# Performance work log

Hardware: AMD Instinct MI355X
Metric: run time of the kernel (lower is better)

## Reference

```python
"""Hybrid decoder layer: parallel head groups (sliding-window GQA with attention sinks || chunkwise retention),
then cross-attention into memory tokens, then a PEER product-key expert FFN, pre-RMSNorm residual trunk.

Inputs:  x (BATCH, SEQ, D_MODEL) f32, mem (BATCH, MEM_LEN, D_MODEL) f32, positions (BATCH, SEQ) int32,
         plus per-layer parameters stacked along a leading DEPTH axis.
Output:  (BATCH, SEQ, D_MODEL) final-RMSNorm-ed residual stream.
"""
import jax, jax.numpy as jnp
from jax import lax

D_MODEL = 2048
BATCH = 8
SEQ = 2048
DEPTH = 1

MEM_LEN = 256
EPS = 1e-6
GN_EPS = 1e-5
ROPE_THETA = 10000.0
HEAD_DIM = 64
ATT_Q_HEADS = 16
ATT_KV_HEADS = 2
ATT_WIDTH = ATT_Q_HEADS * HEAD_DIM
WINDOW = 128
BLOCK = 128
RET_HEADS = 4
RET_HEAD_DIM = 256
RET_WIDTH = RET_HEADS * RET_HEAD_DIM
RET_CHUNK = 128
MIX_WIDTH = ATT_WIDTH + RET_WIDTH
ATT_KV_WIDTH = ATT_KV_HEADS * HEAD_DIM
IN_COLS = ATT_WIDTH + 2 * ATT_KV_WIDTH + 4 * RET_WIDTH
XATT_HEADS = 4
XATT_HEAD_DIM = 128
XATT_WIDTH = XATT_HEADS * XATT_HEAD_DIM
PEER_HEADS = 8
PEER_N_KEYS = 128
PEER_N_EXPERTS = PEER_N_KEYS * PEER_N_KEYS
PEER_QUERY_DIM = 256
PEER_HALF_DIM = PEER_QUERY_DIM // 2
PEER_TOPK = 16
PEER_TOKEN_BLOCK = 128


def rmsnorm(x, g):
    xf = x.astype(jnp.float32)
    y = xf * lax.rsqrt(jnp.mean(xf * xf, axis=-1, keepdims=True) + EPS)
    return (y * g.astype(jnp.float32)).astype(x.dtype)


def rope(x, positions):
    dh = x.shape[-1]
    inv_freq = ROPE_THETA ** (-jnp.arange(0, dh, 2, dtype=jnp.float32) / dh)
    ang = positions.astype(jnp.float32)[..., None] * inv_freq
    cos = jnp.cos(ang)[:, :, None, :]
    sin = jnp.sin(ang)[:, :, None, :]
    xf = x.astype(jnp.float32)
    x1, x2 = xf[..., : dh // 2], xf[..., dh // 2:]
    out = jnp.concatenate([x1 * cos - x2 * sin, x2 * cos + x1 * sin], axis=-1)
    return out.astype(x.dtype)


def sliding_window_attention(q, k, v, sinks):
    B, S = q.shape[0], q.shape[1]
    nb = S // BLOCK
    G = ATT_Q_HEADS // ATT_KV_HEADS
    qb = q.reshape(B, nb, BLOCK, ATT_KV_HEADS, G, HEAD_DIM)
    kb = k.reshape(B, nb, BLOCK, ATT_KV_HEADS, HEAD_DIM)
    vb = v.reshape(B, nb, BLOCK, ATT_KV_HEADS, HEAD_DIM)
    pad = ((0, 0), (1, 0), (0, 0), (0, 0), (0, 0))
    kk = jnp.concatenate([jnp.pad(kb, pad)[:, :-1], kb], axis=2)
    vv = jnp.concatenate([jnp.pad(vb, pad)[:, :-1], vb], axis=2)
    scores = jnp.einsum('bnqhgd,bnkhd->bnhgqk', qb, kk).astype(jnp.float32) * (HEAD_DIM ** -0.5)
    qi = jnp.arange(BLOCK)[:, None] + BLOCK
    ki = jnp.arange(2 * BLOCK)[None, :]
    band = (qi - ki >= 0) & (qi - ki < WINDOW)
    blk = jnp.arange(nb)[:, None, None]
    valid = band[None] & ((blk > 0) | (ki[None] >= BLOCK))
    scores = jnp.where(valid[None, :, None, None], scores, -jnp.inf)
    sink = sinks.astype(jnp.float32).reshape(ATT_KV_HEADS, G)[None, None, :, :, None, None]
    sink = jnp.broadcast_to(sink, scores.shape[:-1] + (1,))
    probs = jax.nn.softmax(jnp.concatenate([scores, sink], axis=-1), axis=-1)[..., :-1]
    out = jnp.einsum('bnhgqk,bnkhd->bnqhgd', probs.astype(v.dtype), vv)
    return out.reshape(B, S, ATT_Q_HEADS, HEAD_DIM)


def retention(q, k, v):
    B, S = q.shape[0], q.shape[1]
    C = RET_CHUNK
    nc = S // C
    qc = q.astype(jnp.float32).reshape(B, nc, C, RET_HEADS, RET_HEAD_DIM)
    kc = k.astype(jnp.float32).reshape(B, nc, C, RET_HEADS, RET_HEAD_DIM) * (RET_HEAD_DIM ** -0.5)
    vc = v.astype(jnp.float32).reshape(B, nc, C, RET_HEADS, RET_HEAD_DIM)
    log_gamma = jnp.log1p(-jnp.exp2(-5.0 - jnp.arange(RET_HEADS, dtype=jnp.float32)))
    idx = jnp.arange(C, dtype=jnp.float32)
    diff = idx[:, None] - idx[None, :]
    decay = jnp.where(diff[None] >= 0, jnp.exp(jnp.maximum(diff, 0.0)[None] * log_gamma[:, None, None]), 0.0)
    inner = jnp.einsum('bnihd,bnjhd->bnhij', qc, kc) * decay[None, None]
    inner_out = jnp.einsum('bnhij,bnjhe->bnihe', inner, vc)
    zeta = jnp.exp((C - 1 - idx)[None, :] * log_gamma[:, None])
    xi = jnp.exp((idx + 1)[None, :] * log_gamma[:, None])
    kv = jnp.einsum('bnjhd,hj,bnjhe->bnhde', kc, zeta, vc)
    chunk_decay = jnp.exp(C * log_gamma)[None, :, None, None]

    def step(state, kv_n):
        return state * chunk_decay + kv_n, state

    init = jnp.zeros((B, RET_HEADS, RET_HEAD_DIM, RET_HEAD_DIM), jnp.float32)
    _, states = lax.scan(step, init, jnp.moveaxis(kv, 1, 0))
    states = jnp.moveaxis(states, 0, 1)
    cross = jnp.einsum('bnihd,hi,bnhde->bnihe', qc, xi, states)
    return (inner_out + cross).reshape(B, S, RET_HEADS, RET_HEAD_DIM)


def hybrid_mixer(xn, positions, w_in, sinks, att_gain, ret_gain, w_out):
    B, S, _ = xn.shape
    dt = xn.dtype
    h = xn @ w_in
    splits = [ATT_WIDTH, ATT_WIDTH + ATT_KV_WIDTH, ATT_WIDTH + 2 * ATT_KV_WIDTH]
    base = ATT_WIDTH + 2 * ATT_KV_WIDTH
    splits += [base + RET_WIDTH, base + 2 * RET_WIDTH, base + 3 * RET_WIDTH]
    qa, ka, va, qr, kr, vr, gr = jnp.split(h, splits, axis=-1)
    qa = rope(qa.reshape(B, S, ATT_Q_HEADS, HEAD_DIM), positions)
    ka = rope(ka.reshape(B, S, ATT_KV_HEADS, HEAD_DIM), positions)
    va = va.reshape(B, S, ATT_KV_HEADS, HEAD_DIM)
    oa = sliding_window_attention(qa, ka, va, sinks).astype(jnp.float32)
    oa = oa * lax.rsqrt(jnp.mean(oa * oa, axis=-1, keepdims=True) + EPS)
    oa = oa.reshape(B, S, ATT_WIDTH) * att_gain.astype(jnp.float32)
    qr = rope(qr.reshape(B, S, RET_HEADS, RET_HEAD_DIM), positions)
    kr = rope(kr.reshape(B, S, RET_HEADS, RET_HEAD_DIM), positions)
    vr = vr.reshape(B, S, RET_HEADS, RET_HEAD_DIM)
    orr = retention(qr, kr, vr)
    mu = jnp.mean(orr, axis=-1, keepdims=True)
    var = jnp.mean(jnp.square(orr - mu), axis=-1, keepdims=True)
    orr = ((orr - mu) * lax.rsqrt(var + GN_EPS)).reshape(B, S, RET_WIDTH) * ret_gain.astype(jnp.float32)
    orr = orr * jax.nn.silu(gr.astype(jnp.float32))
    y = jnp.concatenate([oa, orr], axis=-1).astype(dt)
    return y @ w_out


def memory_cross_attention(xn, memn, w_xq, w_xk, w_xv, w_xo):
    B, S, _ = xn.shape
    M = memn.shape[1]
    q = (xn @ w_xq).reshape(B, S, XATT_HEADS, XATT_HEAD_DIM)
    k = (memn @ w_xk).reshape(B, M, XATT_HEADS, XATT_HEAD_DIM)
    v = (memn @ w_xv).reshape(B, M, XATT_HEADS, XATT_HEAD_DIM)
    s = jnp.einsum('bshd,bmhd->bhsm', q, k).astype(jnp.float32) * (XATT_HEAD_DIM ** -0.5)
    p = jax.nn.softmax(s, axis=-1).astype(v.dtype)
    o = jnp.einsum('bhsm,bmhd->bshd', p, v).reshape(B, S, XATT_WIDTH)
    return o @ w_xo


def peer_ffn(xn, w_pq, sub_keys, expert_u, expert_v):
    B, S, D = xn.shape
    T = B * S
    xt = xn.reshape(T, D)
    q = (xt @ w_pq).reshape(T, PEER_HEADS, 2, PEER_HALF_DIM)
    s = jnp.einsum('thpd,hpkd->thpk', q, sub_keys).astype(jnp.float32)
    s1, i1 = lax.top_k(s[:, :, 0], PEER_TOPK)
    s2, i2 = lax.top_k(s[:, :, 1], PEER_TOPK)
    cand_s = (s1[..., :, None] + s2[..., None, :]).reshape(T, PEER_HEADS, PEER_TOPK * PEER_TOPK)
    cand_i = (i1[..., :, None] * PEER_N_KEYS + i2[..., None, :]).reshape(T, PEER_HEADS, PEER_TOPK * PEER_TOPK)
    top_s, top_pos = lax.top_k(cand_s, PEER_TOPK)
    experts = jnp.take_along_axis(cand_i, top_pos, axis=-1)
    gates = jax.nn.softmax(top_s, axis=-1).astype(xn.dtype)
    nblk = T // PEER_TOKEN_BLOCK
    hk = PEER_HEADS * PEER_TOPK

    def block(args):
        xb, eb, gb = args
        u = jnp.take(expert_u, eb, axis=0)
        act = jax.nn.gelu(jnp.einsum('tkd,td->tk', u, xb), approximate=False)
        v = jnp.take(expert_v, eb, axis=0)
        return jnp.einsum('tk,tkd->td', gb * act, v)

    y = lax.map(block, (xt.reshape(nblk, PEER_TOKEN_BLOCK, D),
                        experts.reshape(nblk, PEER_TOKEN_BLOCK, hk),
                        gates.reshape(nblk, PEER_TOKEN_BLOCK, hk)))
    return y.reshape(B, S, D)


def setup_inputs(seed: int = 0) -> dict:
    key = jax.random.key(seed)
    ks = jax.random.split(key, 24)
    nrm = jax.random.normal
    f32 = jnp.float32

    def gain(k, n):
        return 1.0 + 0.02 * nrm(k, (DEPTH, n), f32)

    x = nrm(ks[0], (BATCH, SEQ, D_MODEL), f32)
    mem = nrm(ks[1], (BATCH, MEM_LEN, D_MODEL), f32)
    offsets = jax.random.randint(ks[2], (BATCH, 1), 0, 4096, dtype=jnp.int32)
    positions = offsets + jnp.arange(SEQ, dtype=jnp.int32)[None, :]
    return {
        "x": x,
        "mem": mem,
        "positions": positions,
        "mix_norm_gain": gain(ks[3], D_MODEL),
        "w_in": nrm(ks[4], (DEPTH, D_MODEL, IN_COLS), f32) * D_MODEL ** -0.5,
        "att_sinks": nrm(ks[5], (DEPTH, ATT_Q_HEADS), f32),
        "att_out_gain": gain(ks[6], ATT_WIDTH),
        "ret_out_gain": gain(ks[7], RET_WIDTH),
        "w_out": nrm(ks[8], (DEPTH, MIX_WIDTH, D_MODEL), f32) * MIX_WIDTH ** -0.5,
        "cross_norm_gain": gain(ks[9], D_MODEL),
        "mem_norm_gain": gain(ks[10], D_MODEL),
        "w_xq": nrm(ks[11], (DEPTH, D_MODEL, XATT_WIDTH), f32) * D_MODEL ** -0.5,
        "w_xk": nrm(ks[12], (DEPTH, D_MODEL, XATT_WIDTH), f32) * D_MODEL ** -0.5,
        "w_xv": nrm(ks[13], (DEPTH, D_MODEL, XATT_WIDTH), f32) * D_MODEL ** -0.5,
        "w_xo": nrm(ks[14], (DEPTH, XATT_WIDTH, D_MODEL), f32) * XATT_WIDTH ** -0.5,
        "ffn_norm_gain": gain(ks[15], D_MODEL),
        "w_peer_q": nrm(ks[16], (DEPTH, D_MODEL, PEER_HEADS * PEER_QUERY_DIM), f32) * D_MODEL ** -0.5,
        "peer_sub_keys": nrm(ks[17], (DEPTH, PEER_HEADS, 2, PEER_N_KEYS, PEER_HALF_DIM), f32) * PEER_HALF_DIM ** -0.5,
        "peer_u": nrm(ks[18], (DEPTH, PEER_N_EXPERTS, D_MODEL), f32) * D_MODEL ** -0.5,
        "peer_v": nrm(ks[19], (DEPTH, PEER_N_EXPERTS, D_MODEL), f32) * (PEER_HEADS * PEER_TOPK) ** -0.5,
        "final_norm_gain": 1.0 + 0.02 * nrm(ks[20], (D_MODEL,), f32),
    }


def reference(x, mem, positions, mix_norm_gain, w_in, att_sinks, att_out_gain, ret_out_gain, w_out,
              cross_norm_gain, mem_norm_gain, w_xq, w_xk, w_xv, w_xo, ffn_norm_gain,
              w_peer_q, peer_sub_keys, peer_u, peer_v, final_norm_gain):
    for l in range(DEPTH):
        x = x + hybrid_mixer(rmsnorm(x, mix_norm_gain[l]), positions, w_in[l], att_sinks[l],
                             att_out_gain[l], ret_out_gain[l], w_out[l])
        x = x + memory_cross_attention(rmsnorm(x, cross_norm_gain[l]), rmsnorm(mem, mem_norm_gain[l]),
                                       w_xq[l], w_xk[l], w_xv[l], w_xo[l])
        x = x + peer_ffn(rmsnorm(x, ffn_norm_gain[l]), w_peer_q[l], peer_sub_keys[l], peer_u[l], peer_v[l])
    return rmsnorm(x, final_norm_gain)
```

## Files before the change

### kernel.hip

```cpp
#include <hip/hip_runtime.h>
#include <cstdio>
#include <cstdint>
#include <cmath>
#ifndef WGM_P1
#define WGM_P1 4
#endif
#ifndef WGM_P3
#define WGM_P3 4
#endif
#ifndef WGM_P4
#define WGM_P4 4
#endif
#ifndef WGM_P6
#define WGM_P6 4
#endif
#ifndef WGM_P7
#define WGM_P7 4
#endif
namespace pg8 {
#define PG8_LAS __attribute__((address_space(3)))
typedef unsigned short bf16_t;
typedef short bf16x8 __attribute__((ext_vector_type(8)));
typedef float f32x4 __attribute__((ext_vector_type(4)));
typedef unsigned u32x4 __attribute__((ext_vector_type(4)));
// ... 675 lines not shown
            bitonic_fix16(A);
            merge16(A, 16); merge16(A, 32);
#pragma unroll
            for (int k = 0; k < 16; ++k) { if (p == 0) S1[k] = A[k]; else S2[k] = A[k]; }
        }
        float s1v[16], s2v[16];
#pragma unroll
        for (int k = 0; k < 16; ++k) { s1v[k] = mono_f(S1[k] & ~127); s2v[k] = mono_f(S2[k] & ~127); }
        int Mx[16];
#pragma unroll
        for (int k = 0; k < 16; ++k) Mx[k] = (int)0x80000000;
#define STAIR4(a0, b0, a1, b1, a2, b2, a3, b3) do { const float _c0 = s1v[a0] + s2v[b0], _c1 = s1v[a1] + s2v[b1], _c2 = s1v[a2] + s2v[b2], _c3 = s1v[a3] + s2v[b3]; \
        const float _m = (g == 0) ? _c0 : (g == 1) ? _c1 : (g == 2) ? _c2 : _c3; const int _cd = (g == 0) ? (255 - (16 * a0 + b0)) : (g == 1) ? (255 - (16 * a1 + b1)) : (g == 2) ? (255 - (16 * a2 + b2)) : (255 - (16 * a3 + b3)); \
        INS16(Mx, (mono_i(_m) & ~255) | _cd); } while (0)
#define STAIR2(a0, b0, a1, b1) do { const float _c0 = s1v[a0] + s2v[b0], _c1 = s1v[a1] + s2v[b1]; const float _m = (g == 0) ? _c0 : _c1; const int _cd = (g == 0) ? (255 - (16 * a0 + b0)) : (255 - (16 * a1 + b1)); \
        const int _key = (mono_i(_m) & ~255) | _cd; INS16(Mx, (g < 2) ? _key : (int)0x80000000); } while (0)
        STAIR4(0, 0, 0, 1, 0, 2, 0, 3);
        STAIR4(0, 4, 0, 5, 0, 6, 0, 7);
        STAIR4(0, 8, 0, 9, 0, 10, 0, 11);
        STAIR4(0, 12, 0, 13, 0, 14, 0, 15);
        STAIR4(1, 0, 1, 1, 1, 2, 1, 3);
        STAIR4(1, 4, 1, 5, 1, 6, 1, 7);
        STAIR4(2, 0, 2, 1, 2, 2, 2, 3);
        STAIR4(2, 4, 3, 0, 3, 1, 3, 2);
        STAIR4(3, 3, 4, 0, 4, 1, 4, 2);
        STAIR4(5, 0, 5, 1, 6, 0, 6, 1);
        STAIR4(7, 0, 7, 1, 8, 0, 9, 0);
        STAIR4(10, 0, 11, 0, 12, 0, 13, 0);
        STAIR2(14, 0, 15, 0);
#undef STAIR4
#undef STAIR2
        merge16(Mx, 16); merge16(Mx, 32);
        const float top = mono_f(Mx[0] & ~255); float wg[4]; int ex[4]; float wsum = 0.f;
#pragma unroll
        for (int i = 0; i < 4; ++i) { const int key = (g == 0) ? Mx[i] : (g == 1) ? Mx[4 + i] : (g == 2) ? Mx[8 + i] : Mx[12 + i];
            wg[i] = __expf(mono_f(key & ~255) - top); wsum += wg[i];
            const int ab = 255 - (key & 255), a = ab >> 4, bb = ab & 15; int e1 = 0, e2 = 0;
#pragma unroll
            for (int k = 0; k < 16; ++k) { e1 = (a == k) ? (127 - (S1[k] & 127)) : e1; e2 = (bb == k) ? (127 - (S2[k] & 127)) : e2; }
            ex[i] = e1 * 128 + e2; }
        wsum += __shfl_xor(wsum, 16); wsum += __shfl_xor(wsum, 32);
        const float inv = 1.f / wsum;
        *(int4*)(EXP + t * 128 + h * 16 + 4 * g) = make_int4(ex[0], ex[1], ex[2], ex[3]);
        *(f32x4*)(GATE + t * 128 + h * 16 + 4 * g) = (f32x4){wg[0] * inv, wg[1] * inv, wg[2] * inv, wg[3] * inv};
    }
    __syncthreads();
}
typedef __bf16 v32bf16 __attribute__((ext_vector_type(32)));
typedef unsigned v6u32 __attribute__((ext_vector_type(6)));
constexpr int ROWB = 1536;
__device__ __forceinline__ float fdot2bf(bf16x2_t a, bf16x2_t b, float c) { return __builtin_amdgcn_fdot2_f32_bf16(a, b, c, false); }
__device__ __forceinline__ void row_to_fp6(const float* src, const float* colgain, unsigned char* dst, float* inv, int lane) {
    f32x4 v[8]; float am = 0.f;
#pragma unroll
    for (int j = 0; j < 8; ++j) { v[j] = *(const f32x4*)(src + 32 * lane + 4 * j); if (colgain) v[j] = v[j] * *(const f32x4*)(colgain + 32 * lane + 4 * j);
        am = fmaxf(am, fmaxf(fmaxf(fabsf(v[j][0]), fabsf(v[j][1])), fmaxf(fabsf(v[j][2]), fabsf(v[j][3])))); }
#pragma unroll
    for (int o = 1; o < 64; o <<= 1) am = fmaxf(am, __shfl_xor(am, o));
    float S = 1.f;
    if (am > 1e-30f) S = __uint_as_float(__float_as_uint(7.5f / am) & 0x7f800000u);
    unsigned pk[6] = {0u, 0u, 0u, 0u, 0u, 0u};
#pragma unroll
    for (int j = 0; j < 8; ++j)
#pragma unroll
        for (int i = 0; i < 4; ++i) { const float t = v[j][i] * S, a = fabsf(t);
            const float cf = (a < 2.f) ? rintf(a * 8.f) : (a < 4.f) ? 16.f + rintf((a - 2.f) * 4.f) : 24.f + rintf((a - 4.f) * 2.f);
            unsigned cd = (unsigned)fminf(cf, 31.f); if (t < 0.f) cd |= 32u;
            const int e = 4 * j + i, bit = 6 * e, dw = bit >> 5, sh = bit & 31;
            pk[dw] |= cd << sh; if (sh > 26) pk[dw + 1] |= cd >> (32 - sh); }
    *(u32x4*)(dst + 16 * lane) = (u32x4){pk[0], pk[1], pk[2], pk[3]}; *(u32x2*)(dst + 1024 + 8 * lane) = (u32x2){pk[4], pk[5]};
    if (lane == 0) *inv = 1.f / S;
}
__device__ __forceinline__ v32bf16 sw_unpack6(v6u32 s) {
    v32bf16 r;
#pragma unroll
    for (int e = 0; e < 32; ++e) { const int bit = 6 * e, dw = bit >> 5, sh = bit & 31; unsigned cd = s[dw] >> sh; if (sh > 26) cd |= s[dw + 1] << (32 - sh); cd &= 63u;
        const unsigned m = cd & 31u; float a = (m < 16u) ? (float)m * 0.125f : (m < 24u) ? 2.f + (float)(m - 16u) * 0.25f : 4.f + (float)(m - 24u) * 0.5f; if (cd & 32u) a = -a; r[e] = (__bf16)a; }
    return r;
}
constexpr int RING = 4;
typedef unsigned v16u32 __attribute__((ext_vector_type(16)));
__device__ __forceinline__ bf16x2_t as_pair(unsigned w) { return __builtin_bit_cast(bf16x2_t, w); }
#define PAIR(r, p) as_pair((r)[(p)])
__device__ __forceinline__ void peer_gather_token(LAS float* cw, LAS int* ew, size_t t, const bf16_t* X, const float* g_ffn, const float* g_fin,
                                                  const unsigned char* UB, const unsigned char* VB, const float* SU, const float* SV, const int* EXP, const float* GATE, float* OUT, int lane, LAS f32x4* xstash) {
    f32x4 xv[8]; float ss = 0.f; u32x4 xq[4];
    const bf16_t* xr = X + t * DM + 32 * lane;
#pragma unroll
    for (int j = 0; j < 4; ++j) xq[j] = *(const u32x4*)(xr + 8 * j);
#pragma unroll
    for (int j = 0; j < 4; ++j) { xv[2 * j] = (f32x4){bf_lo(xq[j].x), bf_hi(xq[j].x), bf_lo(xq[j].y), bf_hi(xq[j].y)}; xv[2 * j + 1] = (f32x4){bf_lo(xq[j].z), bf_hi(xq[j].z), bf_lo(xq[j].w), bf_hi(xq[j].w)}; }
#pragma unroll
    for (int j = 0; j < 8; ++j) ss += (xv[j][0] * xv[j][0] + xv[j][1] * xv[j][1]) + (xv[j][2] * xv[j][2] + xv[j][3] * xv[j][3]);
    ss = wave_sum(ss);
    const float rs = rsqrtf(ss * (1.f / DM) + EPS);
    bf16x2_t xb[16];
#pragma unroll
    for (int j = 0; j < 8; ++j) { const f32x4 a = xv[j] * rs * *(const f32x4*)(g_ffn + 32 * lane + 4 * j); xb[2 * j] = __builtin_bit_cast(bf16x2_t, pk2(a[0], a[1])); xb[2 * j + 1] = __builtin_bit_cast(bf16x2_t, pk2(a[2], a[3])); }
    {
        int k0 = (EXP[t * 128 + lane] << 7) | lane, k1 = (EXP[t * 128 + 64 + lane] << 7) | (64 + lane);
#pragma unroll
        for (int k = 2; k <= 128; k <<= 1)
#pragma unroll
            for (int j = k >> 1; j > 0; j >>= 1) {
                if (j == 64) { const int a = min(k0, k1), c = max(k0, k1); k0 = a; k1 = c; }
                else { const int p0 = __shfl_xor(k0, j), p1 = __shfl_xor(k1, j); const bool lower = (lane & j) == 0;
                       const bool asc0 = (k >= 64) ? true : ((lane & k) == 0), asc1 = (k == 128) ? true : ((k == 64) ? false : ((lane & k) == 0));
                       k0 = (lower == asc0) ? min(k0, p0) : max(k0, p0); k1 = (lower == asc1) ? min(k1, p1) : max(k1, p1); }
            }
        ew[lane] = k0; ew[lane + 64] = k1; }
#pragma unroll
    for (int j = 0; j < 4; ++j) xstash[j * 64 + lane] = __builtin_bit_cast(f32x4, xq[j]);
    asm volatile("s_waitcnt lgkmcnt(0)" ::: "memory");
    u32x4 ra[RING]; u32x2 rc[RING];
#define ROWLOAD(BASE, slot, k) do { const int _e = __builtin_amdgcn_readfirstlane(ew[(k)]) >> 7; const unsigned char* _rp = (BASE) + (size_t)_e * ROWB; \
        ra[slot] = *(const u32x4*)(_rp + 16 * lane); rc[slot] = *(const u32x2*)(_rp + 1024 + 8 * lane); } while (0)
#ifdef PROBE_SW_UNPACK
#define ROWCVT(slot) sw_unpack6((v6u32){ra[slot].x, ra[slot].y, ra[slot].z, ra[slot].w, rc[slot].x, rc[slot].y})
#else
#define ROWCVT(slot) __builtin_amdgcn_cvt_scalef32_pk32_bf16_fp6((v6u32){ra[slot].x, ra[slot].y, ra[slot].z, ra[slot].w, rc[slot].x, rc[slot].y}, 1.0f)
#endif
#pragma unroll
    for (int j = 0; j < RING; ++j) ROWLOAD(UB, j, j);
    const int eloc = ((lane >> 5) & 1) * 8 + ((lane >> 4) & 1) * 4 + ((lane >> 3) & 1) * 2 + ((lane >> 2) & 1);
    for (int b = 0; b < 8; ++b) {
        float part[16];
#pragma unroll
        for (int j = 0; j < 16; ++j) { const int slot = j & (RING - 1); const v16u32 r = __builtin_bit_cast(v16u32, ROWCVT(slot)); float a0 = 0.f, a1 = 0.f;
#pragma unroll
            for (int q = 0; q < 8; ++q) { a0 = fdot2bf(PAIR(r, 2 * q), xb[2 * q], a0); a1 = fdot2bf(PAIR(r, 2 * q + 1), xb[2 * q + 1], a1); }
            part[j] = a0 + a1;
            { const int sn = 16 * b + j + RING; const unsigned char* nb = (sn < 128) ? UB : VB; ROWLOAD(nb, slot, sn & 127); } }
        float q8[8], q4[4], q2[2], q1;
#pragma unroll
        for (int i = 0; i < 8; ++i) { const bool up = (lane & 32) != 0; const float snd = up ? part[i] : part[i + 8], kp = up ? part[i + 8] : part[i]; q8[i] = kp + __shfl_xor(snd, 32); }
#pragma unroll
        for (int i = 0; i < 4; ++i) { const bool up = (lane & 16) != 0; const float snd = up ? q8[i] : q8[i + 4], kp = up ? q8[i + 4] : q8[i]; q4[i] = kp + __shfl_xor(snd, 16); }
#pragma unroll
        for (int i = 0; i < 2; ++i) { const bool up = (lane & 8) != 0; const float snd = up ? q4[i] : q4[i + 2], kp = up ? q4[i + 2] : q4[i]; q2[i] = kp + __shfl_xor(snd, 8); }
        { const bool up = (lane & 4) != 0; const float snd = up ? q2[0] : q2[1], kp = up ? q2[1] : q2[0]; q1 = kp + __shfl_xor(snd, 4); }
        q1 += __shfl_xor(q1, 1); q1 += __shfl_xor(q1, 2);
        if ((lane & 3) == 0) { const int k = 16 * b + eloc; const int key = ew[k], e = key >> 7; const float av = q1 * SU[e]; const float gl = 0.5f * av * (1.f + erff(av * 0.70710678118654752f)); cw[k] = gl * GATE[t * 128 + (key & 127)] * SV[e]; }
    }
    asm volatile("s_waitcnt lgkmcnt(0)" ::: "memory");
    float acc[32];
#pragma unroll
    for (int i = 0; i < 32; ++i) acc[i] = 0.f;
    for (int k0 = 0; k0 < 128; k0 += RING) {
#pragma unroll
        for (int j = 0; j < RING; ++j) { const float cv = cw[k0 + j]; const unsigned clo_u = pk2(cv, 0.f); const bf16x2_t clo = __builtin_bit_cast(bf16x2_t, clo_u), chi = __builtin_bit_cast(bf16x2_t, clo_u << 16);
            const v16u32 r = __builtin_bit_cast(v16u32, ROWCVT(j));
#pragma unroll
            for (int q = 0; q < 16; ++q) { acc[2 * q] = fdot2bf(PAIR(r, q), clo, acc[2 * q]); acc[2 * q + 1] = fdot2bf(PAIR(r, q), chi, acc[2 * q + 1]); }
            const int kn = min(k0 + j + RING, 127); ROWLOAD(VB, j, kn); }
    }
#undef ROWLOAD
#undef ROWCVT
#ifdef PROBE_NO_PEER
#pragma unroll
    for (int i = 0; i < 32; ++i) acc[i] = 0.f;
#endif
    float s3 = 0.f;
#pragma unroll
    for (int j = 0; j < 4; ++j) { const u32x4 q = __builtin_bit_cast(u32x4, xstash[j * 64 + lane]); xv[2 * j] = (f32x4){bf_lo(q.x), bf_hi(q.x), bf_lo(q.y), bf_hi(q.y)}; xv[2 * j + 1] = (f32x4){bf_lo(q.z), bf_hi(q.z), bf_lo(q.w), bf_hi(q.w)}; }
#pragma unroll
    for (int j = 0; j < 8; ++j)
#pragma unroll
        for (int i = 0; i < 4; ++i) { xv[j][i] += acc[4 * j + i]; s3 += xv[j][i] * xv[j][i]; }
    s3 = wave_sum(s3);
    const float r3 = rsqrtf(s3 * (1.f / DM) + EPS);
    float* orow = OUT + t * DM + 32 * lane;
#pragma unroll
    for (int j = 0; j < 8; ++j) { const f32x4 g0 = *(const f32x4*)(g_fin + 32 * lane + 4 * j); *(f32x4*)(orow + 4 * j) = xv[j] * r3 * g0; }
}

constexpr unsigned NF1 = 896;
__device__ __forceinline__ void fp8_chunk(int chunk, int wave, int lane, const float* peer_u, const float* peer_v, const float* g_ffn, unsigned char* UB, unsigned char* VB, float* SU, float* SV) {
#pragma unroll 1
    for (int r = 0; r < 2; ++r) { const int row = chunk * 16 + wave * 2 + r;
        if (row < 16384) row_to_fp6(peer_u + (size_t)row * DM, nullptr, UB + (size_t)row * ROWB, SU + row, lane);
        else row_to_fp6(peer_v + (size_t)(row - 16384) * DM, nullptr, VB + (size_t)(row - 16384) * ROWB, SV + (row - 16384), lane); }
}
constexpr int NWAVES = 8, LDS_BYTES = 163840, MISC_OFF = 159744;
constexpr int N_PHASES = 10;
struct Args { const void* in[21]; float* out; unsigned char* ws; int ph_lo, ph_hi; float inv_freq[128]; };

#define IN_x ((const float*)((const float*)args.in[0]))
#define IN_mem ((const float*)((const float*)args.in[1]))
#define IN_positions ((const int*)((const int*)args.in[2]))
#define IN_g_mix ((const float*)((const float*)args.in[3]))
#define IN_w_in ((const float*)((const float*)args.in[4]))
#define IN_sinks ((const float*)((const float*)args.in[5]))
#define IN_att_gain ((const float*)((const float*)args.in[6]))
#define IN_ret_gain ((const float*)((const float*)args.in[7]))
#define IN_w_out ((const float*)((const float*)args.in[8]))
#define IN_g_cross ((const float*)((const float*)args.in[9]))
#define IN_g_mem ((const float*)((const float*)args.in[10]))
#define IN_w_xq ((const float*)((const float*)args.in[11]))
#define IN_w_xk ((const float*)((const float*)args.in[12]))
#define IN_w_xv ((const float*)((const float*)args.in[13]))
#define IN_w_xo ((const float*)((const float*)args.in[14]))
#define IN_g_ffn ((const float*)((const float*)args.in[15]))
#define IN_w_pq ((const float*)((const float*)args.in[16]))
#define IN_subk ((const float*)((const float*)args.in[17]))
#define IN_peer_u ((const float*)((const float*)args.in[18]))
#define IN_peer_v ((const float*)((const float*)args.in[19]))
#define IN_g_fin ((const float*)((const float*)args.in[20]))
#define IN_out ((float*)(args.out))
#define WIN ((bf16_t*)((bf16_t*)(ws + WS_WIN)))
#define WOUT ((bf16_t*)((bf16_t*)(ws + WS_WOUT)))
#define WXQ ((bf16_t*)((bf16_t*)(ws + WS_WXQ)))
#define WXKV ((bf16_t*)((bf16_t*)(ws + WS_WXKV)))
#define WXO ((bf16_t*)((bf16_t*)(ws + WS_WXO)))
#define WPQ ((bf16_t*)((bf16_t*)(ws + WS_WPQ)))
#define XB ((bf16_t*)((bf16_t*)(ws + WS_XB)))
#define MEMB ((bf16_t*)((bf16_t*)(ws + WS_MEMB)))
#define COSA ((float*)((float*)(ws + WS_COSA)))
#define SINA ((float*)((float*)(ws + WS_SINA)))
#define COSR ((float*)((float*)(ws + WS_COSR)))
#define SINR ((float*)((float*)(ws + WS_SINR)))
#define SS0 ((float*)((float*)(ws + WS_SS0)))
#define SS1 ((float*)((float*)(ws + WS_SS1)))
#define SS2 ((float*)((float*)(ws + WS_SS2)))
#define SSM ((float*)((float*)(ws + WS_SSM)))
#define KX ((bf16_t*)((bf16_t*)(ws + WS_KX)))
#define VX ((bf16_t*)((bf16_t*)(ws + WS_VX)))
#define QX ((bf16_t*)((bf16_t*)(ws + WS_QX)))
#define OX ((bf16_t*)((bf16_t*)(ws + WS_OX)))
#define EXPI ((int*)((int*)(ws + WS_EXP)))
#define GATE ((float*)((float*)(ws + WS_GATE)))
#define Y ((bf16_t*)((bf16_t*)(ws + WS_Y)))
#define PQ ((bf16_t*)((bf16_t*)(ws + WS_Y)))
#define QA ((bf16_t*)((bf16_t*)(ws + WS_QA)))
#define KA ((bf16_t*)((bf16_t*)(ws + WS_KA)))
#define VA ((bf16_t*)((bf16_t*)(ws + WS_VA)))
#define QR ((bf16_t*)((bf16_t*)(ws + WS_QR)))
#define KR ((bf16_t*)((bf16_t*)(ws + WS_KR)))
#define VR ((bf16_t*)((bf16_t*)(ws + WS_VR)))
#define GR ((bf16_t*)((bf16_t*)(ws + WS_GR)))
#define UB ((unsigned char*)(ws + WS_UB))
#define VB ((unsigned char*)(ws + WS_VB))
#define SU ((float*)((float*)(ws + WS_SU)))
#define SV ((float*)((float*)(ws + WS_SV)))
__global__ void __launch_bounds__(NWAVES * 64, 2) fwd_kernel(Args args) {
    extern __shared__ __attribute__((aligned(16))) unsigned char lds_raw[];
    LAS unsigned char* lds = (LAS unsigned char*)lds_raw;
    const int tid = threadIdx.x, lane = tid & 63; const int wave = __builtin_amdgcn_readfirstlane(tid >> 6);
    const int G = gridDim.x; const int bx = blockIdx.x; const int vcu = (G % 8 == 0) ? (bx % 8) * (G / 8) + bx / 8 : bx;
    unsigned char* ws = args.ws;
    float* const out_base = args.out;
    for (int u = tid; u < (LDS_BYTES - MISC_OFF) / 4; u += NWAVES * 64) ((LAS unsigned*)(lds + MISC_OFF))[u] = 0u;
    __syncthreads();
    const int lo = args.ph_lo, hi = args.ph_hi;
    const bool use_bar = (hi - lo) > 1;
    XcdBarrier bar; bar.bar = (unsigned*)(ws + WS_CTL) + 1024; bar.x = 0; bar.st = nullptr;
    if (use_bar) bar = xcd_barrier_post((unsigned*)(ws + WS_CTL) + 1024, (volatile LAS unsigned*)(lds + MISC_OFF) + 8);
// ... 19 lines not shown
            int r = it;
            if (r < I_IN) { p0_transpose_item<true>(IN_w_in, IN_g_mix, DM, IN_COLS, WIN, 0, scr, r, lane); continue; } r -= I_IN;
            if (r < I_XQ) { p0_transpose_item<false>(IN_w_xk, IN_g_mem, DM, 512, WXKV, 0, scr, r, lane); continue; } r -= I_XQ;
            p0_transpose_item<false>(IN_w_xv, IN_g_mem, DM, 512, WXKV, 512, scr, r, lane);
        }
        for (int m = gw; m < T_TOK; m += 2 * NGW) row2_to_bf16(IN_x + (size_t)m * DM, XB + (size_t)m * DM, SS0 + m, (size_t)NGW, lane);
        for (int m = gw; m < MT; m += NGW) row_to_bf16(IN_mem + (size_t)m * DM, MEMB + (size_t)m * DM, SSM + m, lane);
        const int gt = vcu * (NWAVES * 64) + tid, NGT = G * NWAVES * 64;
        for (int i = gt; i < T_TOK * 128; i += NGT) { const int tok = i >> 7, f = i & 127; const float ang = (float)IN_positions[tok] * args.inv_freq[f]; float cc, sn; sincos_red(ang, cc, sn);
            COSR[i] = cc; SINR[i] = sn; }
        for (int i = gt; i < T_TOK * 32; i += NGT) { const int tok = i >> 5, f = i & 31; const float ang = (float)IN_positions[tok] * args.inv_freq[4 * f]; float cc, sn; sincos_red(ang, cc, sn);
            COSA[i] = cc; SINA[i] = sn; }
        for (int i = gt; i < T_TOK; i += NGT) { SS1[i] = 0.f; SS2[i] = 0.f; }
        __syncthreads();
    }
    SEAM(0);
    REP(1) if (PHASE_ON(1) && IN(1)) {
        pg8::Sched S; S.A = (const char*)XB; S.B = (const char*)WIN; S.nM = T_TOK / 256; S.nN = IN_COLS / 256; S.nwg = S.nM * S.nN;
        S.A2 = (const char*)MEMB; S.B2 = (const char*)WXKV; S.nM2 = MT / 256; S.nwg2 = (MT / 256) * 4; S.G = G; S.c = bx; S.WGM = WGM_P1; S.tstep = (size_t)256 * DM * 2;
        EpiP1 E{ws};
        pg8::gemm_phase<EpiP1>(lds, DM, S, E);
        unsigned* qctr = (unsigned*)(ws + WS_CTL) + 8192 + 64; volatile LAS unsigned* qw = (volatile LAS unsigned*)(lds + MISC_OFF) + 16;
        LAS float* scr = (LAS float*)(lds + wave * 8448);
        for (;;) {
            if (tid == 0) qw[0] = atomicAdd(qctr, 1u);
            __syncthreads(); const unsigned chunk = qw[0]; __syncthreads();
            if (chunk >= 640u + NF1) break;
            if (chunk < 640u) { int r = (int)chunk * 8 + wave;
                if (r < 2048) p0_transpose_item<false>(IN_w_out, nullptr, DM, DM, WOUT, 0, scr, r, lane);
                else if ((r -= 2048) < 512) p0_transpose_item<false>(IN_w_xq, IN_g_cross, DM, 512, WXQ, 0, scr, r, lane);
                else if ((r -= 512) < 512) p0_transpose_item<false>(IN_w_xo, nullptr, 512, DM, WXO, 0, scr, r, lane);
                else p0_transpose_item<false>(IN_w_pq, IN_g_ffn, DM, DM, WPQ, 0, scr, r - 512, lane);
            } else fp8_chunk((int)chunk - 640, wave, lane, IN_peer_u, IN_peer_v, IN_g_ffn, UB, VB, SU, SV);
        }
    }
    SEAM(1);
    REP(2) if (PHASE_ON(2) && IN(2)) {
#ifdef PROBE_RET_X
        for (int rr = 0; rr < PROBE_RET_X; ++rr)
#endif
        for (int u = vcu; u < 256; u += G) { const int bh = u >> 3, s = u & 7; ret_unit(lds, bh >> 2, bh & 3, s, QR, KR, VR, GR, IN_ret_gain, Y); ret_unit(lds, bh >> 2, bh & 3, 15 - s, QR, KR, VR, GR, IN_ret_gain, Y); }
#ifdef PROBE_SWA_X
        for (int rr = 0; rr < PROBE_SWA_X; ++rr)
#endif
        for (int u = vcu; u < 256; u += G) swa_unit(lds, u >> 5, (u >> 1) & 15, u & 1, QA, KA, VA, IN_sinks, IN_att_gain, Y);
    }
    SEAM(2);
    if (PHASE_ON(3) && IN(3)) {
        pg8::Sched S; S.A = (const char*)Y; S.B = (const char*)WOUT; S.WGM = WGM_P3; S.nM = T_TOK / 256; S.nN = DM / 256; S.nwg = S.nM * S.nN; S.A2 = nullptr; S.B2 = nullptr; S.nM2 = 1; S.nwg2 = 0; S.G = G; S.c = bx; S.tstep = (size_t)256 * DM * 2;
        EpiRes1 E{XB, SS1};
        pg8::gemm_phase<EpiRes1, false>(lds, DM, S, E);
    }
    SEAM(3);
    REP(4) if (PHASE_ON(4) && IN(4)) {
        pg8::Sched S; S.A = (const char*)XB; S.B = (const char*)WXQ; S.WGM = WGM_P4; S.nM = T_TOK / 256; S.nN = 2; S.nwg = S.nM * S.nN; S.A2 = nullptr; S.B2 = nullptr; S.nM2 = 1; S.nwg2 = 0; S.G = G; S.c = bx; S.tstep = (size_t)256 * DM * 2;
        EpiScale E{QX, 512, SS1, C3Q};
        pg8::gemm_phase<EpiScale>(lds, DM, S, E);
        unsigned* qctr = (unsigned*)(ws + WS_CTL) + 8192; volatile LAS unsigned* qw = (volatile LAS unsigned*)(lds + MISC_OFF) + 16;
        for (;;) {
            if (tid == 0) qw[0] = atomicAdd(qctr, 1u);
            __syncthreads(); const unsigned chunk = qw[0] + NF1; __syncthreads();
            if (chunk >= 2048u) break;
            fp8_chunk((int)chunk, wave, lane, IN_peer_u, IN_peer_v, IN_g_ffn, UB, VB, SU, SV);
        }
    }
    SEAM(4);
    REP(5) if (PHASE_ON(5) && IN(5)) { for (int u = vcu; u < 256; u += G) xattn_unit(lds, u >> 5, (u >> 3) & 3, u & 7, QX, KX, VX, OX); }
    SEAM(5);
    if (PHASE_ON(6) && IN(6)) {
        pg8::Sched S; S.A = (const char*)OX; S.B = (const char*)WXO; S.WGM = WGM_P6; S.nM = T_TOK / 256; S.nN = DM / 256; S.nwg = S.nM * S.nN; S.A2 = nullptr; S.B2 = nullptr; S.nM2 = 1; S.nwg2 = 0; S.G = G; S.c = bx; S.tstep = (size_t)256 * 512 * 2;
        EpiRes2 E{XB, SS2};
        pg8::gemm_phase<EpiRes2, false>(lds, 512, S, E);
    }
    SEAM(6);
    REP(7) if (PHASE_ON(7) && IN(7)) {
        pg8::Sched S; S.A = (const char*)XB; S.B = (const char*)WPQ; S.WGM = WGM_P7; S.nM = T_TOK / 256; S.nN = DM / 256; S.nwg = S.nM * S.nN; S.A2 = nullptr; S.B2 = nullptr; S.nM2 = 1; S.nwg2 = 0; S.G = G; S.c = bx; S.tstep = (size_t)256 * DM * 2;
        EpiScale E{PQ, DM, SS2, 1.f};
        pg8::gemm_phase<EpiScale>(lds, DM, S, E);
        asm volatile("s_waitcnt vmcnt(0)" ::: "memory"); __syncthreads();
        { pg8::Unit u; for (int i = 0; S.next(i, u); ++i) peer_topk_unit(lds, u.pm, u.pn, PQ, IN_subk, EXPI, GATE); }
    }
    SEAM(7);
    if (PHASE_ON(9) && IN(9)) {
        LAS float* cw = (LAS float*)(lds + wave * 1024); LAS int* ew = (LAS int*)(lds + wave * 1024 + 512);
        LAS f32x4* xstash = (LAS f32x4*)(lds + 8192 + wave * 8192);
        for (int t = gw; t < T_TOK; t += NGW) peer_gather_token(cw, ew, (size_t)t, XB, IN_g_ffn, IN_g_fin, UB, VB, SU, SV, EXPI, GATE, IN_out, lane, xstash);
    }
#undef IN
#undef SEAM
}

extern "C" void kernel_launch(void* const* d_in, const int* in_sizes, int n_in, void* d_out, int out_size, void* d_ws, size_t ws_size, hipStream_t stream) {
    static int grid = 0;
    if (grid == 0) {
        if (n_in != 21 || out_size != T_TOK * DM || ws_size < WS_END) { fprintf(stderr, "kernel_launch: unexpected problem (n_in %d out %d ws %zu)\n", n_in, out_size, ws_size); grid = -1; return; }
        int dev = 0, cus = 0;
        if (hipGetDevice(&dev) != hipSuccess || hipDeviceGetAttribute(&cus, hipDeviceAttributeMultiprocessorCount, dev) != hipSuccess) { grid = -1; return; }
        if (hipFuncSetAttribute((const void*)fwd_kernel, hipFuncAttributeMaxDynamicSharedMemorySize, LDS_BYTES) != hipSuccess) { fprintf(stderr, "kernel_launch: hipFuncSetAttribute failed\n"); grid = -1; return; }
        (void)hipGetLastError();
        grid = cus;
    }
    if (grid < 0) return;
    (void)hipMemsetAsync((char*)d_ws + WS_CTL, 0, CTL_ZERO_BYTES, stream);
    Args a{};
    for (int i = 0; i < 21; ++i) a.in[i] = d_in[i];
    a.out = (float*)d_out; a.ws = (unsigned char*)d_ws;
    for (int i = 0; i < 128; ++i) a.inv_freq[i] = (float)pow(10000.0, -(double)(2 * i) / 256.0);
#ifdef MK_PER_PHASE
    for (int p = 0; p < N_PHASES; ++p) { a.ph_lo = p; a.ph_hi = p + 1;
#ifdef REPEAT_LAUNCH
        if (p == REPEAT_LAUNCH) for (int r = 0; r < 4; ++r) hipLaunchKernelGGL(fwd_kernel, dim3(grid), dim3(NWAVES * 64), LDS_BYTES, stream, a);
#endif
        hipLaunchKernelGGL(fwd_kernel, dim3(grid), dim3(NWAVES * 64), LDS_BYTES, stream, a); }
#else
    a.ph_lo = 0; a.ph_hi = N_PHASES; hipLaunchKernelGGL(fwd_kernel, dim3(grid), dim3(NWAVES * 64), LDS_BYTES, stream, a);
#endif
}
```

Before: 1.759 ms.

## Software-pipeline PEER gather across tokens with double-buffered per-token LDS state

Restructures the PEER gather phase into a per-wave persistent loop. While the current token's V-rows are being accumulated, the next token's activations and expert indices are fetched, sorted, normalized and committed into a second LDS buffer. The first U-row loads for the next token are issued at the tail of the current token, and per-expert scale and gate values are pre-gathered into LDS. The ffn and final norm gains are staged once in LDS instead of being read from global memory per token. This hides per-token startup latency (global loads, bitonic sort, RMSNorm) behind compute, at the cost of more LDS per wave and higher register pressure.

```diff
diff --git a/kernel.hip b/kernel.hip
--- a/kernel.hip
+++ b/kernel.hip
@@ -781,96 +781,109 @@
 typedef unsigned v16u32 __attribute__((ext_vector_type(16)));
 __device__ __forceinline__ bf16x2_t as_pair(unsigned w) { return __builtin_bit_cast(bf16x2_t, w); }
 #define PAIR(r, p) as_pair((r)[(p)])
-__device__ __forceinline__ void peer_gather_token(LAS float* cw, LAS int* ew, size_t t, const bf16_t* X, const float* g_ffn, const float* g_fin,
-                                                  const unsigned char* UB, const unsigned char* VB, const float* SU, const float* SV, const int* EXP, const float* GATE, float* OUT, int lane, LAS f32x4* xstash) {
-    f32x4 xv[8]; float ss = 0.f; u32x4 xq[4];
-    const bf16_t* xr = X + t * DM + 32 * lane;
-#pragma unroll
-    for (int j = 0; j < 4; ++j) xq[j] = *(const u32x4*)(xr + 8 * j);
-#pragma unroll
-    for (int j = 0; j < 4; ++j) { xv[2 * j] = (f32x4){bf_lo(xq[j].x), bf_hi(xq[j].x), bf_lo(xq[j].y), bf_hi(xq[j].y)}; xv[2 * j + 1] = (f32x4){bf_lo(xq[j].z), bf_hi(xq[j].z), bf_lo(xq[j].w), bf_hi(xq[j].w)}; }
-#pragma unroll
-    for (int j = 0; j < 8; ++j) ss += (xv[j][0] * xv[j][0] + xv[j][1] * xv[j][1]) + (xv[j][2] * xv[j][2] + xv[j][3] * xv[j][3]);
-    ss = wave_sum(ss);
-    const float rs = rsqrtf(ss * (1.f / DM) + EPS);
-    bf16x2_t xb[16];
-#pragma unroll
-    for (int j = 0; j < 8; ++j) { const f32x4 a = xv[j] * rs * *(const f32x4*)(g_ffn + 32 * lane + 4 * j); xb[2 * j] = __builtin_bit_cast(bf16x2_t, pk2(a[0], a[1])); xb[2 * j + 1] = __builtin_bit_cast(bf16x2_t, pk2(a[2], a[3])); }
-    {
-        int k0 = (EXP[t * 128 + lane] << 7) | lane, k1 = (EXP[t * 128 + 64 + lane] << 7) | (64 + lane);
-#pragma unroll
-        for (int k = 2; k <= 128; k <<= 1)
-#pragma unroll
-            for (int j = k >> 1; j > 0; j >>= 1) {
-                if (j == 64) { const int a = min(k0, k1), c = max(k0, k1); k0 = a; k1 = c; }
-                else { const int p0 = __shfl_xor(k0, j), p1 = __shfl_xor(k1, j); const bool lower = (lane & j) == 0;
-                       const bool asc0 = (k >= 64) ? true : ((lane & k) == 0), asc1 = (k == 128) ? true : ((k == 64) ? false : ((lane & k) == 0));
-                       k0 = (lower == asc0) ? min(k0, p0) : max(k0, p0); k1 = (lower == asc1) ? min(k1, p1) : max(k1, p1); }
-            }
-        ew[lane] = k0; ew[lane + 64] = k1; }
-#pragma unroll
-    for (int j = 0; j < 4; ++j) xstash[j * 64 + lane] = __builtin_bit_cast(f32x4, xq[j]);
+#define PG_EW(p)  ((LAS int*)(wb + 512 + (p) * 512))
+#define PG_SU(p)  ((LAS float*)(wb + 1536 + (p) * 512))
+#define PG_GV(p)  ((LAS float*)(wb + 2560 + (p) * 512))
+#define PG_ST(p)  ((LAS f32x4*)(wb + 4096 + (p) * 4096))
+__device__ __forceinline__ void peer_gather_wave(LAS unsigned char* wb, LAS const float* gl, int tfirst, int tstep, const bf16_t* X,
+                                                 const unsigned char* UBp, const unsigned char* VBp, const float* SUp, const float* SVp, const int* EXP, const float* GATEp, float* OUT, int lane) {
+    LAS float* cw = (LAS float*)wb;
+    u32x4 xq[4]; int kA, kB, s0k, s1k; float su0, su1, sv0, sv1, gt0, gt1; bf16x2_t xb[16];
+    u32x4 ra[RING]; u32x2 rc[RING];
+    const int eloc = ((lane >> 5) & 1) * 8 + ((lane >> 4) & 1) * 4 + ((lane >> 3) & 1) * 2 + ((lane >> 2) & 1);
+#define ROWLOAD(BASE, slot, EW, k) do { const int _e = __builtin_amdgcn_readfirstlane((EW)[(k)]) >> 7; const unsigned char* _rp = (BASE) + (size_t)_e * ROWB; \
+        ra[slot] = *(const u32x4*)(_rp + 16 * lane); rc[slot] = *(const u32x2*)(_rp + 1024 + 8 * lane); } while (0)
+#define ROWCVT(slot) __builtin_amdgcn_cvt_scalef32_pk32_bf16_fp6((v6u32){ra[slot].x, ra[slot].y, ra[slot].z, ra[slot].w, rc[slot].x, rc[slot].y}, 1.0f)
+#define TOK_FETCH(t) do { const bf16_t* _xr = X + (size_t)(t) * DM + 32 * lane; _Pragma("unroll") for (int j = 0; j < 4; ++j) xq[j] = *(const u32x4*)(_xr + 8 * j); \
+        kA = EXP[(size_t)(t) * 128 + lane]; kB = EXP[(size_t)(t) * 128 + 64 + lane]; } while (0)
+#define TOK_SORT(t) do { int k0 = (kA << 7) | lane, k1 = (kB << 7) | (64 + lane); \
+        _Pragma("unroll") for (int k = 2; k <= 128; k <<= 1) _Pragma("unroll") for (int j = k >> 1; j > 0; j >>= 1) { \
+            if (j == 64) { const int a_ = min(k0, k1), c_ = max(k0, k1); k0 = a_; k1 = c_; } \
+            else { const int p0 = __shfl_xor(k0, j), p1 = __shfl_xor(k1, j); const bool lower = (lane & j) == 0; \
+                   const bool asc0 = (k >= 64) ? true : ((lane & k) == 0), asc1 = (k == 128) ? true : ((k == 64) ? false : ((lane & k) == 0)); \
+                   k0 = (lower == asc0) ? min(k0, p0) : max(k0, p0); k1 = (lower == asc1) ? min(k1, p1) : max(k1, p1); } } \
+        s0k = k0; s1k = k1; su0 = SUp[k0 >> 7]; sv0 = SVp[k0 >> 7]; gt0 = GATEp[(size_t)(t) * 128 + (k0 & 127)]; su1 = SUp[k1 >> 7]; sv1 = SVp[k1 >> 7]; gt1 = GATEp[(size_t)(t) * 128 + (k1 & 127)]; } while (0)
+#define TOK_COMMIT(p) do { PG_EW(p)[lane] = s0k; PG_EW(p)[lane + 64] = s1k; PG_SU(p)[lane] = su0; PG_SU(p)[lane + 64] = su1; PG_GV(p)[lane] = gt0 * sv0; PG_GV(p)[lane + 64] = gt1 * sv1; } while (0)
+#define TOK_XB(p) do { f32x4 xv[8]; float ss = 0.f; \
+        _Pragma("unroll") for (int j = 0; j < 4; ++j) { xv[2 * j] = (f32x4){bf_lo(xq[j].x), bf_hi(xq[j].x), bf_lo(xq[j].y), bf_hi(xq[j].y)}; xv[2 * j + 1] = (f32x4){bf_lo(xq[j].z), bf_hi(xq[j].z), bf_lo(xq[j].w), bf_hi(xq[j].w)}; } \
+        _Pragma("unroll") for (int j = 0; j < 8; ++j) ss += (xv[j][0] * xv[j][0] + xv[j][1] * xv[j][1]) + (xv[j][2] * xv[j][2] + xv[j][3] * xv[j][3]); \
+        ss = wave_sum(ss); const float rs = rsqrtf(ss * (1.f / DM) + EPS); \
+        _Pragma("unroll") for (int j = 0; j < 8; ++j) { const f32x4 a = xv[j] * rs * *(LAS const f32x4*)(gl + 32 * lane + 4 * j); xb[2 * j] = __builtin_bit_cast(bf16x2_t, pk2(a[0], a[1])); xb[2 * j + 1] = __builtin_bit_cast(bf16x2_t, pk2(a[2], a[3])); } \
+        _Pragma("unroll") for (int j = 0; j < 4; ++j) PG_ST(p)[j * 64 + lane] = __builtin_bit_cast(f32x4, xq[j]); } while (0)
+#define V_ROWS(K0, K1, cur) for (int k0 = (K0); k0 < (K1); k0 += RING) { _Pragma("unroll") for (int j = 0; j < RING; ++j) { \
+            const float cv = cw[k0 + j]; const unsigned clo_u = pk2(cv, 0.f); const bf16x2_t clo = __builtin_bit_cast(bf16x2_t, clo_u), chi = __builtin_bit_cast(bf16x2_t, clo_u << 16); \
+            const v16u32 r = __builtin_bit_cast(v16u32, ROWCVT(j)); \
+            _Pragma("unroll") for (int q = 0; q < 16; ++q) { acc[2 * q] = fdot2bf(PAIR(r, q), clo, acc[2 * q]); acc[2 * q + 1] = fdot2bf(PAIR(r, q), chi, acc[2 * q + 1]); } \
+            ROWLOAD(VBp, j, PG_EW(cur), k0 + j + RING); } }
+
+    TOK_FETCH(tfirst); TOK_SORT(tfirst); TOK_COMMIT(0); TOK_XB(0);
     asm volatile("s_waitcnt lgkmcnt(0)" ::: "memory");
-    u32x4 ra[RING]; u32x2 rc[RING];
-#define ROWLOAD(BASE, slot, k) do { const int _e = __builtin_amdgcn_readfirstlane(ew[(k)]) >> 7; const unsigned char* _rp = (BASE) + (size_t)_e * ROWB; \
-        ra[slot] = *(const u32x4*)(_rp + 16 * lane); rc[slot] = *(const u32x2*)(_rp + 1024 + 8 * lane); } while (0)
-#ifdef PROBE_SW_UNPACK
-#define ROWCVT(slot) sw_unpack6((v6u32){ra[slot].x, ra[slot].y, ra[slot].z, ra[slot].w, rc[slot].x, rc[slot].y})
-#else
-#define ROWCVT(slot) __builtin_amdgcn_cvt_scalef32_pk32_bf16_fp6((v6u32){ra[slot].x, ra[slot].y, ra[slot].z, ra[slot].w, rc[slot].x, rc[slot].y}, 1.0f)
-#endif
-#pragma unroll
-    for (int j = 0; j < RING; ++j) ROWLOAD(UB, j, j);
-    const int eloc = ((lane >> 5) & 1) * 8 + ((lane >> 4) & 1) * 4 + ((lane >> 3) & 1) * 2 + ((lane >> 2) & 1);
-    for (int b = 0; b < 8; ++b) {
-        float part[16];
-#pragma unroll
-        for (int j = 0; j < 16; ++j) { const int slot = j & (RING - 1); const v16u32 r = __builtin_bit_cast(v16u32, ROWCVT(slot)); float a0 = 0.f, a1 = 0.f;
-#pragma unroll
-            for (int q = 0; q < 8; ++q) { a0 = fdot2bf(PAIR(r, 2 * q), xb[2 * q], a0); a1 = fdot2bf(PAIR(r, 2 * q + 1), xb[2 * q + 1], a1); }
-            part[j] = a0 + a1;
-            { const int sn = 16 * b + j + RING; const unsigned char* nb = (sn < 128) ? UB : VB; ROWLOAD(nb, slot, sn & 127); } }
-        float q8[8], q4[4], q2[2], q1;
-#pragma unroll
-        for (int i = 0; i < 8; ++i) { const bool up = (lane & 32) != 0; const float snd = up ? part[i] : part[i + 8], kp = up ? part[i + 8] : part[i]; q8[i] = kp + __shfl_xor(snd, 32); }
-#pragma unroll
-        for (int i = 0; i < 4; ++i) { const bool up = (lane & 16) != 0; const float snd = up ? q8[i] : q8[i + 4], kp = up ? q8[i + 4] : q8[i]; q4[i] = kp + __shfl_xor(snd, 16); }
-#pragma unroll
-        for (int i = 0; i < 2; ++i) { const bool up = (lane & 8) != 0; const float snd = up ? q4[i] : q4[i + 2], kp = up ? q4[i + 2] : q4[i]; q2[i] = kp + __shfl_xor(snd, 8); }
-        { const bool up = (lane & 4) != 0; const float snd = up ? q2[0] : q2[1], kp = up ? q2[1] : q2[0]; q1 = kp + __shfl_xor(snd, 4); }
-        q1 += __shfl_xor(q1, 1); q1 += __shfl_xor(q1, 2);
-        if ((lane & 3) == 0) { const int k = 16 * b + eloc; const int key = ew[k], e = key >> 7; const float av = q1 * SU[e]; const float gl = 0.5f * av * (1.f + erff(av * 0.70710678118654752f)); cw[k] = gl * GATE[t * 128 + (key & 127)] * SV[e]; }
-    }
-    asm volatile("s_waitcnt lgkmcnt(0)" ::: "memory");
-    float acc[32];
-#pragma unroll
-    for (int i = 0; i < 32; ++i) acc[i] = 0.f;
-    for (int k0 = 0; k0 < 128; k0 += RING) {
-#pragma unroll
-        for (int j = 0; j < RING; ++j) { const float cv = cw[k0 + j]; const unsigned clo_u = pk2(cv, 0.f); const bf16x2_t clo = __builtin_bit_cast(bf16x2_t, clo_u), chi = __builtin_bit_cast(bf16x2_t, clo_u << 16);
+#pragma unroll
+    for (int j = 0; j < RING; ++j) ROWLOAD(UBp, j, PG_EW(0), j);
+    int cur = 0;
+#pragma unroll 1
+    for (int t = tfirst; t < T_TOK; t += tstep, cur ^= 1) {
+        const int nxt = cur ^ 1; const int tn = (t + tstep < T_TOK) ? t + tstep : t;
+#pragma unroll 1
+        for (int b = 0; b < 8; ++b) {
+            float part[16];
+#pragma unroll
+            for (int j = 0; j < 16; ++j) { const int slot = j & (RING - 1); const v16u32 r = __builtin_bit_cast(v16u32, ROWCVT(slot)); float a0 = 0.f, a1 = 0.f;
+#pragma unroll
+                for (int q = 0; q < 8; ++q) { a0 = fdot2bf(PAIR(r, 2 * q), xb[2 * q], a0); a1 = fdot2bf(PAIR(r, 2 * q + 1), xb[2 * q + 1], a1); }
+                part[j] = a0 + a1;
+                { const int sn = 16 * b + j + RING; const unsigned char* nb = (sn < 128) ? UBp : VBp; ROWLOAD(nb, slot, PG_EW(cur), sn & 127); } }
+            float q8[8], q4[4], q2[2], q1;
+#pragma unroll
+            for (int i = 0; i < 8; ++i) { const bool up = (lane & 32) != 0; const float snd = up ? part[i] : part[i + 8], kp = up ? part[i + 8] : part[i]; q8[i] = kp + __shfl_xor(snd, 32); }
+#pragma unroll
+            for (int i = 0; i < 4; ++i) { const bool up = (lane & 16) != 0; const float snd = up ? q8[i] : q8[i + 4], kp = up ? q8[i + 4] : q8[i]; q4[i] = kp + __shfl_xor(snd, 16); }
+#pragma unroll
+            for (int i = 0; i < 2; ++i) { const bool up = (lane & 8) != 0; const float snd = up ? q4[i] : q4[i + 2], kp = up ? q4[i + 2] : q4[i]; q2[i] = kp + __shfl_xor(snd, 8); }
+            { const bool up = (lane & 4) != 0; const float snd = up ? q2[0] : q2[1], kp = up ? q2[1] : q2[0]; q1 = kp + __shfl_xor(snd, 4); }
+            q1 += __shfl_xor(q1, 1); q1 += __shfl_xor(q1, 2);
+            if ((lane & 3) == 0) { const int k = 16 * b + eloc; const float av = q1 * PG_SU(cur)[k]; const float gel = 0.5f * av * (1.f + erff(av * 0.70710678118654752f)); cw[k] = gel * PG_GV(cur)[k]; }
+        }
+        asm volatile("s_waitcnt lgkmcnt(0)" ::: "memory");
+        float acc[32];
+#pragma unroll
+        for (int i = 0; i < 32; ++i) acc[i] = 0.f;
+        TOK_FETCH(tn);
+        V_ROWS(0, 32, cur)
+        TOK_SORT(tn);
+        V_ROWS(32, 64, cur)
+        TOK_COMMIT(nxt);
+        V_ROWS(64, 96, cur)
+        TOK_XB(nxt);
+        V_ROWS(96, 128 - RING, cur)
+        asm volatile("s_waitcnt lgkmcnt(0)" ::: "memory");
+#pragma unroll
+        for (int j = 0; j < RING; ++j) { const int k = 128 - RING + j;
+            const float cv = cw[k]; const unsigned clo_u = pk2(cv, 0.f); const bf16x2_t clo = __builtin_bit_cast(bf16x2_t, clo_u), chi = __builtin_bit_cast(bf16x2_t, clo_u << 16);
             const v16u32 r = __builtin_bit_cast(v16u32, ROWCVT(j));
 #pragma unroll
             for (int q = 0; q < 16; ++q) { acc[2 * q] = fdot2bf(PAIR(r, q), clo, acc[2 * q]); acc[2 * q + 1] = fdot2bf(PAIR(r, q), chi, acc[2 * q + 1]); }
-            const int kn = min(k0 + j + RING, 127); ROWLOAD(VB, j, kn); }
+            ROWLOAD(UBp, j, PG_EW(nxt), j); }
+        f32x4 xo[8]; float s3 = 0.f;
+#pragma unroll
+        for (int j = 0; j < 4; ++j) { const u32x4 q = __builtin_bit_cast(u32x4, PG_ST(cur)[j * 64 + lane]); xo[2 * j] = (f32x4){bf_lo(q.x), bf_hi(q.x), bf_lo(q.y), bf_hi(q.y)}; xo[2 * j + 1] = (f32x4){bf_lo(q.z), bf_hi(q.z), bf_lo(q.w), bf_hi(q.w)}; }
+#pragma unroll
+        for (int j = 0; j < 8; ++j)
+#pragma unroll
+            for (int i = 0; i < 4; ++i) { xo[j][i] += acc[4 * j + i]; s3 += xo[j][i] * xo[j][i]; }
+        s3 = wave_sum(s3);
+        const float r3 = rsqrtf(s3 * (1.f / DM) + EPS);
+        float* orow = OUT + (size_t)t * DM + 32 * lane;
+#pragma unroll
+        for (int j = 0; j < 8; ++j) { const f32x4 g0 = *(LAS const f32x4*)(gl + DM + 32 * lane + 4 * j); *(f32x4*)(orow + 4 * j) = xo[j] * r3 * g0; }
     }
 #undef ROWLOAD
 #undef ROWCVT
-#ifdef PROBE_NO_PEER
-#pragma unroll
-    for (int i = 0; i < 32; ++i) acc[i] = 0.f;
-#endif
-    float s3 = 0.f;
-#pragma unroll
-    for (int j = 0; j < 4; ++j) { const u32x4 q = __builtin_bit_cast(u32x4, xstash[j * 64 + lane]); xv[2 * j] = (f32x4){bf_lo(q.x), bf_hi(q.x), bf_lo(q.y), bf_hi(q.y)}; xv[2 * j + 1] = (f32x4){bf_lo(q.z), bf_hi(q.z), bf_lo(q.w), bf_hi(q.w)}; }
-#pragma unroll
-    for (int j = 0; j < 8; ++j)
-#pragma unroll
-        for (int i = 0; i < 4; ++i) { xv[j][i] += acc[4 * j + i]; s3 += xv[j][i] * xv[j][i]; }
-    s3 = wave_sum(s3);
-    const float r3 = rsqrtf(s3 * (1.f / DM) + EPS);
-    float* orow = OUT + t * DM + 32 * lane;
-#pragma unroll
-    for (int j = 0; j < 8; ++j) { const f32x4 g0 = *(const f32x4*)(g_fin + 32 * lane + 4 * j); *(f32x4*)(orow + 4 * j) = xv[j] * r3 * g0; }
+#undef TOK_FETCH
+#undef TOK_SORT
+#undef TOK_COMMIT
+#undef TOK_XB
+#undef V_ROWS
 }
 
 constexpr unsigned NF1 = 896;
@@ -1056,9 +1069,10 @@
     }
     SEAM(7);
     if (PHASE_ON(9) && IN(9)) {
-        LAS float* cw = (LAS float*)(lds + wave * 1024); LAS int* ew = (LAS int*)(lds + wave * 1024 + 512);
-        LAS f32x4* xstash = (LAS f32x4*)(lds + 8192 + wave * 8192);
-        for (int t = gw; t < T_TOK; t += NGW) peer_gather_token(cw, ew, (size_t)t, XB, IN_g_ffn, IN_g_fin, UB, VB, SU, SV, EXPI, GATE, IN_out, lane, xstash);
+        LAS float* gl = (LAS float*)(lds + 98304);
+        for (int i = tid; i < DM; i += NWAVES * 64) { gl[i] = IN_g_ffn[i]; gl[DM + i] = IN_g_fin[i]; }
+        __syncthreads();
+        if (gw < T_TOK) peer_gather_wave(lds + wave * 12288, gl, gw, NGW, XB, UB, VB, SU, SV, EXPI, GATE, IN_out, lane);
     }
 #undef IN
 #undef SEAM
```

Result: no change. 1.737 ms (-1.2%).
